# Performance work log

Measured on AMD Instinct MI355X. Metric: run time of the kernel, lower is better.

Reference implementation:

```python
"""One inference step of a 1-layer hybrid streaming encoder (Griffin-style parallel branches).

Each layer: RMSNorm -> one combined input projection whose columns are split among
  (a) stick-breaking attention (8 heads x 64, no softmax, no positional encoding, strictly causal per frame)
  (b) short gated convolution mixer (512 channels: y = B * conv3(C * x_in), causal depthwise width 3)
  (c) two per-channel sigmoid branch gates (D_MODEL wide each);
each branch is projected to D_MODEL, merged by its gate, then one output projection; residual add;
RMSNorm -> squared-ReLU MLP (4*D_MODEL); residual add; per-layer input embedding p[i] projected to
D_MODEL and gated by sigmoid of a projection of the RMSNormed residual; residual add. Final RMSNorm.

Inputs:
  x_prompt (BATCH, SEQ, D_MODEL), x_sample (DEC_BATCH, DEC_SEQ, D_MODEL)
  p_prompt (DEPTH, BATCH, SEQ, 256), p_sample (DEPTH, DEC_BATCH, DEC_SEQ, 256)
  cache_k, cache_v (DEPTH, DEC_BATCH, PAST_LEN, N_HEADS, HEAD_DIM)  K/V rows of the cached frames
  cache_conv (DEPTH, DEC_BATCH, CONV_K-1, CONV_WIDTH)              last conv input rows
Output tuple:
  (y_prompt (BATCH, SEQ, D_MODEL),
   y_sample (DEC_BATCH, DEC_SEQ, D_MODEL),
   k_prompt (DEPTH, BATCH, SEQ, N_HEADS, HEAD_DIM), v_prompt (same),
   conv_prompt (DEPTH, BATCH, CONV_K-1, CONV_WIDTH),
   k_sample (DEPTH, DEC_BATCH, DEC_SEQ, N_HEADS, HEAD_DIM), v_sample (same),
   conv_sample (DEPTH, DEC_BATCH, CONV_K-1, CONV_WIDTH))
"""
import math
import jax, jax.numpy as jnp
from jax import lax
import numpy as np

D_MODEL = 1024
BATCH = 4
SEQ = 8192
DEPTH = 1
DEC_BATCH = 32
DEC_SEQ = 32
PAST_LEN = 2048

N_HEADS = 8
HEAD_DIM = 64
SB_WIDTH = N_HEADS * HEAD_DIM
CONV_WIDTH = 512
CONV_K = 3
PLE_DIM = 256
D_FF = 4 * D_MODEL
Q_BLOCK = 128
EPS = 1e-6
SPLITS = tuple(int(s) for s in np.cumsum([SB_WIDTH, SB_WIDTH, SB_WIDTH, CONV_WIDTH, CONV_WIDTH, CONV_WIDTH, D_MODEL]))
N_PROJ = 3 * SB_WIDTH + 3 * CONV_WIDTH + 2 * D_MODEL


def rmsnorm(x, g):
    xf = x.astype(jnp.float32)
    y = xf * lax.rsqrt(jnp.mean(xf * xf, axis=-1, keepdims=True) + EPS)
    return y.astype(x.dtype) * g


def stick_breaking(q, k, v, q_pos, k_pos):
    """q (B,Tq,H,D), k/v (B,Tk,H,D), q_pos (Tq,), k_pos (Tk,). Strictly causal (s < t).
    A[t,s] = beta[t,s] * prod_{s<j<t} (1 - beta[t,j]), in log space."""
    scale = 1.0 / math.sqrt(HEAD_DIM)
    z = jnp.einsum('bqhd,bkhd->bhqk', q.astype(jnp.float32), k.astype(jnp.float32)) * scale
    mask = k_pos[None, :] < q_pos[:, None]
    log_1m = jnp.where(mask, jax.nn.log_sigmoid(-z), 0.0)
    tail = lax.cumsum(log_1m, axis=3, reverse=True) - log_1m
    a = jnp.where(mask, jnp.exp(jax.nn.log_sigmoid(z) + tail), 0.0)
    out = jnp.einsum('bhqk,bkhd->bqhd', a, v.astype(jnp.float32))
    return out.astype(v.dtype)


def sb_prompt(q, k, v):
    """Sweep 128-query blocks over the whole prompt; keys are all prompt frames (masked)."""
    b, t, h, d = q.shape
    nb = t // Q_BLOCK
    qb = q.reshape(b, nb, Q_BLOCK, h, d).swapaxes(0, 1)
    pos = jnp.arange(t, dtype=jnp.int32).reshape(nb, Q_BLOCK)
    kpos = jnp.arange(t, dtype=jnp.int32)
    out = lax.map(lambda a: stick_breaking(a[0], k, v, a[1], kpos), (qb, pos))
    return out.swapaxes(0, 1).reshape(b, t, h, d)


def causal_conv(u, buf, w):
    """Depthwise causal conv of width CONV_K. u (B,T,C), buf (B,CONV_K-1,C), w (CONV_K,C)."""
    t = u.shape[1]
    up = jnp.concatenate([buf, u], axis=1)
    y = sum(w[j] * up[:, j:j + t] for j in range(CONV_K))
    return y, up[:, -(CONV_K - 1):]


def layer(x, p, attend, conv_buf, g_mix, w_in, conv_w, w_attn_out, w_conv_out, w_o,
          g_ffn, w_up, w_down, g_ple, w_ple_gate, w_ple):
    b, t, _ = x.shape
    h = rmsnorm(x, g_mix)
    proj = h @ w_in
    q, k, v, cb, cc, cx, ga, gc = jnp.split(proj, SPLITS, axis=-1)
    q = q.reshape(b, t, N_HEADS, HEAD_DIM)
    k = k.reshape(b, t, N_HEADS, HEAD_DIM)
    v = v.reshape(b, t, N_HEADS, HEAD_DIM)
    y_attn = attend(q, k, v).reshape(b, t, SB_WIDTH) @ w_attn_out
    conv_out, new_buf = causal_conv(cc * cx, conv_buf, conv_w)
    y_conv = (cb * conv_out) @ w_conv_out
    merged = jax.nn.sigmoid(ga) * y_attn + jax.nn.sigmoid(gc) * y_conv
    x = x + merged @ w_o
    f = jnp.square(jax.nn.relu(rmsnorm(x, g_ffn) @ w_up)) @ w_down
    x = x + f
    x = x + jax.nn.sigmoid(rmsnorm(x, g_ple) @ w_ple_gate) * (p @ w_ple)
    return x, k, v, new_buf


def setup_inputs(seed: int = 0) -> dict:
    key = jax.random.key(seed)
    ks = jax.random.split(key, 24)
    f32 = jnp.float32
    n = lambda k, shape, s: jax.random.normal(k, shape, f32) * s
    return {
        "x_prompt": n(ks[0], (BATCH, SEQ, D_MODEL), 1.0),
        "x_sample": n(ks[1], (DEC_BATCH, DEC_SEQ, D_MODEL), 1.0),
        "p_prompt": n(ks[2], (DEPTH, BATCH, SEQ, PLE_DIM), 1.0),
        "p_sample": n(ks[3], (DEPTH, DEC_BATCH, DEC_SEQ, PLE_DIM), 1.0),
        "cache_k": n(ks[4], (DEPTH, DEC_BATCH, PAST_LEN, N_HEADS, HEAD_DIM), 1.0),
        "cache_v": n(ks[5], (DEPTH, DEC_BATCH, PAST_LEN, N_HEADS, HEAD_DIM), 1.0),
        "cache_conv": n(ks[6], (DEPTH, DEC_BATCH, CONV_K - 1, CONV_WIDTH), 1.0),
        "g_mix": 1.0 + n(ks[7], (DEPTH, D_MODEL), 0.02),
        "w_in": n(ks[8], (DEPTH, D_MODEL, N_PROJ), D_MODEL ** -0.5),
        "conv_w": n(ks[9], (DEPTH, CONV_K, CONV_WIDTH), CONV_K ** -0.5),
        "w_attn_out": n(ks[10], (DEPTH, SB_WIDTH, D_MODEL), SB_WIDTH ** -0.5),
        "w_conv_out": n(ks[11], (DEPTH, CONV_WIDTH, D_MODEL), CONV_WIDTH ** -0.5),
        "w_o": n(ks[12], (DEPTH, D_MODEL, D_MODEL), D_MODEL ** -0.5),
        "g_ffn": 1.0 + n(ks[13], (DEPTH, D_MODEL), 0.02),
        "w_up": n(ks[14], (DEPTH, D_MODEL, D_FF), D_MODEL ** -0.5),
        "w_down": n(ks[15], (DEPTH, D_FF, D_MODEL), D_FF ** -0.5),
        "g_ple": 1.0 + n(ks[16], (DEPTH, D_MODEL), 0.02),
        "w_ple_gate": n(ks[17], (DEPTH, D_MODEL, D_MODEL), D_MODEL ** -0.5),
        "w_ple": n(ks[18], (DEPTH, PLE_DIM, D_MODEL), PLE_DIM ** -0.5),
        "g_final": 1.0 + n(ks[19], (D_MODEL,), 0.02),
    }


def reference(x_prompt, x_sample, p_prompt, p_sample, cache_k, cache_v, cache_conv,
              g_mix, w_in, conv_w, w_attn_out, w_conv_out, w_o,
              g_ffn, w_up, w_down, g_ple, w_ple_gate, w_ple, g_final):
    xp, xs = x_prompt, x_sample
    kp_l, vp_l, cp_l, ks_l, vs_l, cs_l = [], [], [], [], [], []
    for i in range(DEPTH):
        w = (g_mix[i], w_in[i], conv_w[i], w_attn_out[i], w_conv_out[i], w_o[i],
             g_ffn[i], w_up[i], w_down[i], g_ple[i], w_ple_gate[i], w_ple[i])
        buf0 = jnp.zeros((xp.shape[0], CONV_K - 1, CONV_WIDTH), xp.dtype)
        xp, kp, vp, cp = layer(xp, p_prompt[i], sb_prompt, buf0, *w)
        ck, cv = cache_k[i], cache_v[i]
        past = ck.shape[1]

        def sb_sample(q, k, v, ck=ck, cv=cv, past=past):
            t = q.shape[1]
            kk = jnp.concatenate([ck, k], axis=1)
            vv = jnp.concatenate([cv, v], axis=1)
            q_pos = past + jnp.arange(t, dtype=jnp.int32)
            k_pos = jnp.arange(past + t, dtype=jnp.int32)
            return stick_breaking(q, kk, vv, q_pos, k_pos)

        xs, ks_, vs_, cs = layer(xs, p_sample[i], sb_sample, cache_conv[i], *w)
        kp_l.append(kp); vp_l.append(vp); cp_l.append(cp)
        ks_l.append(ks_); vs_l.append(vs_); cs_l.append(cs)
    y_prompt = rmsnorm(xp, g_final)
    y_sample = rmsnorm(xs, g_final)
    return (y_prompt, y_sample,
            jnp.stack(kp_l), jnp.stack(vp_l), jnp.stack(cp_l),
            jnp.stack(ks_l), jnp.stack(vs_l), jnp.stack(cs_l))
```

## Files before the change

kernel.hip:

```cpp
#include <hip/hip_runtime.h>
#include <hip/hip_cooperative_groups.h>
#include <cstdio>
#include <cstdint>
namespace cg = cooperative_groups;

#define DI __device__ __forceinline__
typedef unsigned short bf16_t;
typedef short bf16x8 __attribute__((ext_vector_type(8)));
typedef float f32x4 __attribute__((ext_vector_type(4)));
typedef float f32x2 __attribute__((ext_vector_type(2)));
typedef float f32x16 __attribute__((ext_vector_type(16)));
typedef unsigned u32x4 __attribute__((ext_vector_type(4)));
typedef unsigned u32x2 __attribute__((ext_vector_type(2)));
typedef __bf16 bf16v2 __attribute__((ext_vector_type(2)));

constexpr int D = 1024, NPROJ = 5120, MP = 32768, MS = 1024, M = MP + MS, SEQ = 8192, DSEQ = 32, PAST = 2048;
constexpr int NH = 8, HD = 64, SBW = 512, CW = 512, PLE = 256, DFF = 4096, P4W = 4096;
constexpr float EPS = 1e-6f;
constexpr size_t O_Y = 0, O_KP = (size_t)M * D, O_VP = O_KP + (size_t)MP * SBW, O_CP = O_VP + (size_t)MP * SBW,
                 O_KS = O_CP + 4 * 2 * CW, O_VS = O_KS + (size_t)MS * SBW, O_CS = O_VS + (size_t)MS * SBW;
constexpr size_t W_IN = 0, W_AO = W_IN + (size_t)NPROJ * D * 2, W_CO = W_AO + (size_t)D * SBW * 2, W_O = W_CO + (size_t)D * CW * 2,
                 W_UP = W_O + (size_t)D * D * 2, W_DN = W_UP + (size_t)DFF * D * 2, W_PG = W_DN + (size_t)D * DFF * 2,
                 W_PL = W_PG + (size_t)D * D * 2, W_RS0 = W_PL + (size_t)D * PLE * 2, W_SS = W_RS0 + (size_t)M * 4,
                 W_PB = W_SS + (size_t)3 * M * 4, W_RA = W_PB + (size_t)M * PLE * 2, W_RB = W_RA + (size_t)M * D * 2,
                 W_RC = W_RB + (size_t)M * D * 2, W_BAR = W_RC + (size_t)M * P4W * 2, W_END = W_BAR + 16384;

struct Params {
  const float *x_p, *x_s, *p_p, *p_s, *cache_k, *cache_v, *cache_conv;
  const float *g_mix, *w_in, *conv_w, *w_ao, *w_co, *w_o, *g_ffn, *w_up, *w_dn, *g_ple, *w_pg, *w_pl, *g_final;
  float* out; unsigned char* ws;
};

extern __shared__ __attribute__((aligned(16))) unsigned char dyn_lds[];

DI unsigned pk2(float lo, float hi) { f32x2 f = {lo, hi}; bf16v2 b = __builtin_convertvector(f, bf16v2); return __builtin_bit_cast(unsigned, b); }
DI float bf2f(unsigned h16) { return __uint_as_float(h16 << 16); }
DI float bflo(unsigned u) { return __uint_as_float(u << 16); }
DI float bfhi(unsigned u) { return __uint_as_float(u & 0xffff0000u); }
DI bf16x8 cvt8(f32x4 a, f32x4 b) { u32x4 u = {pk2(a.x, a.y), pk2(a.z, a.w), pk2(b.x, b.y), pk2(b.z, b.w)}; return __builtin_bit_cast(bf16x8, u); }
DI float sigmoidf_(float v) { return 1.f / (1.f + __expf(-v)); }
DI float wave_sum(float v) {
#pragma unroll
  for (int o = 1; o < 64; o <<= 1) v += __shfl_xor(v, o);
  return v;
}

constexpr int BM = 256, BK = 64, HALF = 128, NXCD = 8, WGM = 8, HT = HALF * BK, SHM_B = 8 * HT * 2;
DI int lds_byte(int r, int c) { int st = (r >> 4) * 2 + (c >> 5), rr = r & 15, cc = c & 31, ob = rr * 64 + cc * 2; return st * 1024 + (ob ^ (((ob >> 9) & 1) << 5)); }
DI void stage_rc(int b, int& R, int& C) { int st = b / 1024, sb = b % 1024, swz = sb ^ (((sb >> 9) & 1) << 5); R = (st >> 1) * 16 + swz / 64; C = (st & 1) * 32 + (swz % 64) / 2; }

DI bool tile_order(int i, int G, int c, int nM, int nN, int& pm, int& pn) {
  const int nwg = nM * nN; const long L = (long)i * G + c; if (L >= nwg) return false;
  int wgid = (int)L; { const int q = nwg / NXCD, r = nwg % NXCD, xcd = wgid % NXCD, off = wgid / NXCD; wgid = (xcd < r ? xcd * (q + 1) : r * (q + 1) + (xcd - r) * q) + off; }
  const int nig = WGM * nN, gid = wgid / nig, fm = gid * WGM, gsz = (nM - fm) < WGM ? (nM - fm) : WGM;
  pm = fm + ((wgid % nig) % gsz); pn = (wgid % nig) / gsz; return true;
}

typedef f32x4 acc_t[2][2][4][2];
DI void gemm_kloop(const bf16_t* __restrict__ A, const bf16_t* __restrict__ Bt, const int K, const int brow, const int bcol, acc_t& acc) {
  bf16_t* shm = (bf16_t*)dyn_lds;
  int tid = threadIdx.x; asm volatile("" : "+v"(tid));
#define SA(b, h) (shm + ((b) * 2 + (h)) * HT)
#define SB(b, h) (shm + (4 + (b) * 2 + (h)) * HT)
#define STAGE(P, BASE, br, kt) do { const char* _ub = (const char*)(BASE) + ((size_t)(br) * K + (size_t)(kt) * BK) * 2; \
    __builtin_amdgcn_global_load_lds((const unsigned*)(_ub + voff0), (unsigned*)((char*)(P) + wbase), 16, 0, 0); \
    __builtin_amdgcn_global_load_lds((const unsigned*)(_ub + voff1), (unsigned*)((char*)(P) + wbase + 8192), 16, 0, 0); } while (0)
#define LDA(dst, b, h) for (int m = 0; m < 4; ++m) for (int k = 0; k < 2; ++k) \
    dst[m][k] = *reinterpret_cast<const bf16x8*>((char*)SA(b, h) + lds_byte(wr * 64 + m * 16 + fr, k * 32 + fq * 8))
#define LDB(dst, b, h) for (int n = 0; n < 2; ++n) for (int k = 0; k < 2; ++k) \
    dst[n][k] = *reinterpret_cast<const bf16x8*>((char*)SB(b, h) + lds_byte(wc * 32 + n * 16 + fr, k * 32 + fq * 8))
#define MMA(ai, bj, At_, Bt_) do { __builtin_amdgcn_s_setprio(1); \
    for (int m = 0; m < 4; ++m) for (int n = 0; n < 2; ++n) for (int k = 0; k < 2; ++k) \
      acc[ai][bj][m][n] = __builtin_amdgcn_mfma_f32_16x16x32_bf16(Bt_[n][k], At_[m][k], acc[ai][bj][m][n], 0, 0, 0); \
    __builtin_amdgcn_s_setprio(0); } while (0)
#define WAIT_V(n) asm volatile("s_waitcnt vmcnt(" #n ")" ::: "memory")
#define WAIT_L(n) asm volatile("s_waitcnt lgkmcnt(" #n ")" ::: "memory")
#define BAR __builtin_amdgcn_s_barrier()
#define SCHED __builtin_amdgcn_sched_barrier(0)
  const int wid = tid >> 6, lane = tid & 63, wr = wid >> 2, wc = wid & 3, fr = lane & 15, fq = lane >> 4;
  bf16x8 At[4][2], B0[2][2], B1[2][2];
  const int nt = K / BK;
  const int wbase = __builtin_amdgcn_readfirstlane((tid & ~63) * 16);
  unsigned voff0, voff1;
  { int r_, c_; stage_rc(tid * 16, r_, c_); voff0 = (unsigned)(r_ * K + c_) * 2u; stage_rc(tid * 16 + 8192, r_, c_); voff1 = (unsigned)(r_ * K + c_) * 2u; }
  STAGE(SB(0, 0), Bt, bcol, 0); STAGE(SA(0, 0), A, brow, 0);
  STAGE(SB(0, 1), Bt, bcol + HALF, 0); STAGE(SA(0, 1), A, brow + HALF, 0);
  if (wr == 1) BAR;
  WAIT_V(4); BAR;
  STAGE(SB(1, 0), Bt, bcol, 1); STAGE(SA(1, 0), A, brow, 1); STAGE(SB(1, 1), Bt, bcol + HALF, 1);
  WAIT_V(6); BAR;
  for (int t = 0; t < nt - 2; t += 2) {
    LDB(B0, 0, 0); SCHED; LDA(At, 0, 0); STAGE(SA(1, 1), A, brow + HALF, t + 1);
    WAIT_L(8); BAR; WAIT_L(0); MMA(0, 0, At, B0); BAR; SCHED;
    LDB(B1, 0, 1); STAGE(SB(0, 0), Bt, bcol, t + 2);
    BAR; WAIT_L(0); MMA(0, 1, At, B1); BAR;
    LDA(At, 0, 1); STAGE(SA(0, 0), A, brow, t + 2);
    BAR; WAIT_L(0); MMA(1, 0, At, B0); BAR; SCHED;
    STAGE(SB(0, 1), Bt, bcol + HALF, t + 2);
    WAIT_V(6); BAR; MMA(1, 1, At, B1); BAR;
    LDB(B0, 1, 0); SCHED; LDA(At, 1, 0); STAGE(SA(0, 1), A, brow + HALF, t + 2);
    WAIT_L(8); BAR; WAIT_L(0); MMA(0, 0, At, B0); BAR; SCHED;
    LDB(B1, 1, 1); STAGE(SB(1, 0), Bt, bcol, t + 3);
    BAR; WAIT_L(0); MMA(0, 1, At, B1); BAR;
    LDA(At, 1, 1); STAGE(SA(1, 0), A, brow, t + 3);
    BAR; WAIT_L(0); MMA(1, 0, At, B0); BAR; SCHED;
    STAGE(SB(1, 1), Bt, bcol + HALF, t + 3);
    WAIT_V(6); BAR; MMA(1, 1, At, B1); BAR;
  }
  { LDB(B0, 0, 0); LDA(At, 0, 0); STAGE(SA(1, 1), A, brow + HALF, nt - 1);
    BAR; WAIT_L(0); MMA(0, 0, At, B0); BAR;
    LDB(B1, 0, 1); BAR; WAIT_L(0); MMA(0, 1, At, B1); BAR;
    LDA(At, 0, 1); WAIT_V(4); BAR; WAIT_L(0); MMA(1, 0, At, B0); MMA(1, 1, At, B1); BAR; }
  { LDB(B0, 1, 0); LDA(At, 1, 0); WAIT_V(2); BAR; WAIT_L(0); MMA(0, 0, At, B0); BAR;
    LDB(B1, 1, 1); WAIT_V(0); BAR; WAIT_L(0); MMA(0, 1, At, B1); BAR;
    LDA(At, 1, 1); BAR; WAIT_L(0); MMA(1, 0, At, B0); MMA(1, 1, At, B1); BAR; }
  if (wr == 0) BAR;
}
template <class F>
DI void epi_call(acc_t& acc, const int brow, const int bcol, const F& f) {
  int tid2 = threadIdx.x, brow2 = brow, bcol2 = bcol;
  asm volatile("" : "+v"(tid2), "+s"(brow2), "+s"(bcol2));
  const int wid2 = tid2 >> 6, lane2 = tid2 & 63;
  f(acc, brow2, bcol2, wid2 >> 2, wid2 & 3, lane2 & 15, lane2 >> 4);
}
template <class Epi>
DI void gemm_tile(const bf16_t* __restrict__ A, const bf16_t* __restrict__ Bt, const int K, const int brow, const int bcol, const Epi& epi) {
  acc_t acc = {};
  gemm_kloop(A, Bt, K, brow, bcol, acc);
  epi_call(acc, brow, bcol, epi);
}

template <class Epi>
DI void gemm_phase(const bf16_t* A, const bf16_t* Bt, int Mrows, int N, int K, const Epi& epi) {
  const int nM = Mrows / BM, nN = N / BM;
  for (int i = 0;; ++i) {
    int pm, pn; if (!tile_order(i, gridDim.x, blockIdx.x, nM, nN, pm, pn)) break;
    gemm_tile(A, Bt, K, pm * BM, pn * BM, epi);
  }
}

DI void st_bf16x4(bf16_t* p, f32x4 v) { u32x2 u = {pk2(v.x, v.y), pk2(v.z, v.w)}; *(u32x2*)p = u; }
DI f32x4 ld_bf16x4(const bf16_t* p) { u32x2 u = *(const u32x2*)p; f32x4 v = {bflo(u.x), bfhi(u.x), bflo(u.y), bfhi(u.y)}; return v; }

#define EPI_ROWS for (int ai = 0; ai < 2; ++ai) for (int m = 0; m < 4; ++m)
#define EPI_COLS for (int bj = 0; bj < 2; ++bj) for (int n = 0; n < 2; ++n)
#define EPI_BJ for (int bj = 0; bj < 2; ++bj)
#define EPI_ROW (brow + ai * HALF + wr * 64 + m * 16 + fr)
#define EPI_COL (bcol + bj * HALF + wc * 32 + n * 16 + fq * 4)
#define EPI_COL8 (bcol + bj * HALF + wc * 32 + fq * 8)
DI void st_bf16x8(bf16_t* p, f32x4 a, f32x4 b) { u32x4 u = {pk2(a.x, a.y), pk2(a.z, a.w), pk2(b.x, b.y), pk2(b.z, b.w)}; *(u32x4*)p = u; }
DI void unpack8(const u32x4 u, f32x4& a, f32x4& b) { a = (f32x4){bflo(u.x), bfhi(u.x), bflo(u.y), bfhi(u.y)}; b = (f32x4){bflo(u.z), bfhi(u.z), bflo(u.w), bfhi(u.w)}; }

struct EpiIn {
  const float* rs0; bf16_t* proj4; float* out;
  DI void operator()(const acc_t& acc, int brow, int bcol, int wr, int wc, int fr, int fq) const {
    float rr[2][4];
#pragma unroll
    EPI_ROWS rr[ai][m] = rs0[EPI_ROW];
    if (bcol >= 512 && bcol < 1536) {
#pragma unroll
      EPI_ROWS { const int row = EPI_ROW; const float r = rr[ai][m];
#pragma unroll
        EPI_COLS { const int col = EPI_COL; f32x4 v = acc[ai][bj][m][n] * r;
          const int isv = bcol >= 1024; const int c = col - (isv ? 1024 : 512);
          float* dst = (row < MP) ? out + (isv ? O_VP : O_KP) + (size_t)row * SBW + c : out + (isv ? O_VS : O_KS) + (size_t)(row - MP) * SBW + c;
          *(f32x4*)dst = v; } }
    } else if (bcol < 2048) {
      const float sc = (bcol < 512) ? 0.18033688011112042f   : 1.f; const int sh = (bcol < 512) ? 0 : 1024;
#pragma unroll
      EPI_ROWS { const int row = EPI_ROW; const float r = rr[ai][m] * sc;
#pragma unroll
        EPI_BJ { st_bf16x8(proj4 + (size_t)row * P4W + (EPI_COL8 - sh), acc[ai][bj][m][0] * r, acc[ai][bj][m][1] * r); } }
    } else {
      const bool gate = bcol >= 3072; const int t = ((bcol - (gate ? 3072 : 2048)) >> 8) * 128;
#pragma unroll
      EPI_ROWS { const int row = EPI_ROW; const float r = rr[ai][m]; const int ch = t + wc * 32 + fq * 8;
        const f32x4 a0 = acc[ai][0][m][0] * r, a1 = acc[ai][0][m][1] * r, b0 = acc[ai][1][m][0] * r, b1 = acc[ai][1][m][1] * r;
        if (!gate) { st_bf16x8(proj4 + (size_t)row * P4W + 1024 + ch, a0 * b0, a1 * b1); }
        else { f32x4 rho0, rho1, sg0, sg1;
#pragma unroll
          for (int e = 0; e < 4; ++e) {
            { const float ea = __expf(-a0[e]), eb = __expf(-fmaxf(b0[e], -80.f)); sg0[e] = 1.f / (1.f + eb); rho0[e] = (1.f + eb) / (1.f + ea); }
            { const float ea = __expf(-a1[e]), eb = __expf(-fmaxf(b1[e], -80.f)); sg1[e] = 1.f / (1.f + eb); rho1[e] = (1.f + eb) / (1.f + ea); } }
          st_bf16x8(proj4 + (size_t)row * P4W + 2048 + ch, rho0, rho1); st_bf16x8(proj4 + (size_t)row * P4W + 3072 + ch, sg0, sg1); } }
    }
  }
};
template <bool FINAL>
struct EpiGate {
  const bf16_t* proj4; int off; bf16_t* merged;
  DI void operator()(acc_t& acc, int brow, int bcol, int wr, int wc, int fr, int fq) const {
    u32x4 g[2][4][2];
#pragma unroll
    EPI_ROWS { const int row = EPI_ROW;
#pragma unroll
      EPI_BJ g[ai][m][bj] = *(const u32x4*)(proj4 + (size_t)row * P4W + off + EPI_COL8); }
#pragma unroll
    EPI_ROWS { const int row = EPI_ROW;
#pragma unroll
      EPI_BJ { f32x4 g0, g1; unpack8(g[ai][m][bj], g0, g1);
        if (FINAL) st_bf16x8(merged + (size_t)row * D + EPI_COL8, acc[ai][bj][m][0] * g0, acc[ai][bj][m][1] * g1);
        else { acc[ai][bj][m][0] *= g0; acc[ai][bj][m][1] *= g1; } } }
  }
};
template <int MODE>
struct EpiRes {
  const float *x_p, *x_s; const bf16_t* resb; bf16_t* outb; float* ss; const float* ssprev; const bf16_t* pe;
  DI void operator()(const acc_t& acc, int brow, int bcol, int wr, int wc, int fr, int fq) const {
#pragma unroll
    for (int ai = 0; ai < 2; ++ai) {
      f32x4 resf[4][2][2]; u32x4 resh[4][2], peh[4][2]; float rr[4];
#pragma unroll
      for (int m = 0; m < 4; ++m) { const int row = EPI_ROW;
        if (MODE == 2) rr[m] = ssprev[row];
#pragma unroll
        EPI_BJ { const int col = EPI_COL8;
          if (MODE == 0) { const float* xp = (row < MP) ? x_p + (size_t)row * D + col : x_s + (size_t)(row - MP) * D + col;
            resf[m][bj][0] = *(const f32x4*)xp; resf[m][bj][1] = *(const f32x4*)(xp + 4); }
          else resh[m][bj] = *(const u32x4*)(resb + (size_t)row * D + col);
          if (MODE == 2) peh[m][bj] = *(const u32x4*)(pe + (size_t)row * D + col); } }
#pragma unroll
      for (int m = 0; m < 4; ++m) { const int row = EPI_ROW; float part = 0.f; float r = 0.f;
        if (MODE == 2) r = rsqrtf(rr[m] * (1.f / D) + EPS);
#pragma unroll
        EPI_BJ { const int col = EPI_COL8; f32x4 a0 = acc[ai][bj][m][0], a1 = acc[ai][bj][m][1]; f32x4 r0, r1;
          if (MODE == 0) { r0 = resf[m][bj][0]; r1 = resf[m][bj][1]; } else unpack8(resh[m][bj], r0, r1);
          if (MODE == 2) { f32x4 e0, e1; unpack8(peh[m][bj], e0, e1); a0 = a0 * r; a1 = a1 * r;
            const f32x4 s0 = {sigmoidf_(a0.x), sigmoidf_(a0.y), sigmoidf_(a0.z), sigmoidf_(a0.w)}, s1 = {sigmoidf_(a1.x), sigmoidf_(a1.y), sigmoidf_(a1.z), sigmoidf_(a1.w)};
            a0 = s0 * e0; a1 = s1 * e1; }
          const f32x4 o0 = r0 + a0, o1 = r1 + a1;
          st_bf16x8(outb + (size_t)row * D + col, o0, o1);
          part += (o0.x * o0.x + o0.y * o0.y + o0.z * o0.z + o0.w * o0.w) + (o1.x * o1.x + o1.y * o1.y + o1.z * o1.z + o1.w * o1.w); }
        part += __shfl_xor(part, 16); part += __shfl_xor(part, 32);
        if (fq == 0) atomicAdd(ss + row, part); }
    }
  }
};
struct EpiUp {
  const float* ss1; bf16_t* u;
  DI void operator()(const acc_t& acc, int brow, int bcol, int wr, int wc, int fr, int fq) const {
    float rr[2][4];
#pragma unroll
    EPI_ROWS rr[ai][m] = ss1[EPI_ROW];
#pragma unroll
    EPI_ROWS { const int row = EPI_ROW; const float r = rsqrtf(rr[ai][m] * (1.f / D) + EPS);
#pragma unroll
      EPI_BJ { f32x4 a0 = acc[ai][bj][m][0] * r, a1 = acc[ai][bj][m][1] * r;
        const f32x4 z0 = {fmaxf(a0.x, 0.f), fmaxf(a0.y, 0.f), fmaxf(a0.z, 0.f), fmaxf(a0.w, 0.f)}, z1 = {fmaxf(a1.x, 0.f), fmaxf(a1.y, 0.f), fmaxf(a1.z, 0.f), fmaxf(a1.w, 0.f)};
        st_bf16x8(u + (size_t)row * DFF + EPI_COL8, z0 * z0, z1 * z1); } }
  }
};
struct EpiPe {
  bf16_t* pe;
  DI void operator()(const acc_t& acc, int brow, int bcol, int wr, int wc, int fr, int fq) const {
#pragma unroll
    EPI_ROWS { const int row = EPI_ROW;
#pragma unroll
      EPI_BJ { st_bf16x8(pe + (size_t)row * D + EPI_COL8, acc[ai][bj][m][0], acc[ai][bj][m][1]); } }
  }
};

DI int win_perm(int n) {
  if (n < 2048) return n;
  if (n < 3072) { const int r = n - 2048, c = r & 511; return 2048 + 256 * (c >> 7) + ((r >> 9) ? 128 : 0) + (c & 127); }
  const int r = n - 3072, c = r & 1023; return 3072 + 256 * (c >> 7) + ((r >> 10) ? 128 : 0) + (c & 127);
}
template <bool PERM>
DI void transpose_item(const float* __restrict__ W, const float* __restrict__ g, int K, int N, bf16_t* __restrict__ WT, float* scr, int item, int lane) {
  const int nblk = N / 32, kb = item / nblk, nb = item % nblk, k0 = 64 * kb, n0 = 32 * nb;
  const int n0d = PERM ? win_perm(n0) : n0;
  const bool p32 = !(PERM && n0 >= 512 && n0 < 1536);
#pragma unroll 8
  for (int i = 0; i < 32; ++i) { const int kk = 2 * i + (lane >> 5); float w = W[(size_t)(k0 + kk) * N + n0 + (lane & 31)]; if (g) w *= g[k0 + kk]; scr[kk * 33 + (lane & 31)] = w; }
  asm volatile("s_waitcnt lgkmcnt(0)" ::: "memory");
  const int c = lane & 7;
#pragma unroll
  for (int j = 0; j < 4; ++j) { const int n = (lane >> 3) + 8 * j; const int ns = p32 ? (8 * ((n & 15) >> 2) + 4 * (n >> 4) + (n & 3)) : n; const float* s = scr + (8 * c) * 33 + ns;
    u32x4 o = {pk2(s[0 * 33], s[1 * 33]), pk2(s[2 * 33], s[3 * 33]), pk2(s[4 * 33], s[5 * 33]), pk2(s[6 * 33], s[7 * 33])};
    *(u32x4*)(WT + (size_t)(n0d + n) * K + k0 + 8 * c) = o; }
  asm volatile("s_waitcnt lgkmcnt(0)" ::: "memory");
}

#define MFMA32(a, b, c) __builtin_amdgcn_mfma_f32_32x32x16_bf16((a), (b), (c), 0, 0, 0)
DI void attn_load(const float* __restrict__ Kp, const float* __restrict__ Vp, int i, int half, f32x4 (&kr)[8], float (&vr)[32]) {
#pragma unroll
  for (int s = 0; s < 4; ++s) { const f32x4* kp = (const f32x4*)(Kp + (size_t)i * SBW + 16 * s + 8 * half); kr[2 * s] = kp[0]; kr[2 * s + 1] = kp[1]; }
#pragma unroll
  for (int s = 0; s < 2; ++s)
#pragma unroll
    for (int jj = 0; jj < 8; ++jj) { const int key = 16 * s + 8 * (jj >> 2) + 4 * half + (jj & 3);
      vr[(2 * s) * 8 + jj] = Vp[(size_t)key * SBW + i]; vr[(2 * s + 1) * 8 + jj] = Vp[(size_t)key * SBW + 32 + i]; }
}
template <bool DIAG>
DI void attn_weights(const f32x16& sacc, int i, int half, float& C, float (&a)[16]) {
  float be[16], om[16];
#pragma unroll
  for (int r = 0; r < 16; ++r) { const float z = sacc[r];
    const float e = __builtin_amdgcn_exp2f(-fabsf(z)), rc = __builtin_amdgcn_rcpf(1.f + e), er = e * rc;
    float b = (z >= 0.f) ? rc : er, o = (z >= 0.f) ? er : rc;
    if (DIAG) { const int key = (r & 3) + 8 * (r >> 2) + 4 * half; const bool valid = key < i; b = valid ? b : 0.f; o = valid ? o : 1.f; }
    be[r] = b; om[r] = o; }
  float G[4], Pn[4];
#pragma unroll
  for (int g = 0; g < 4; ++g) { G[g] = (om[4 * g] * om[4 * g + 1]) * (om[4 * g + 2] * om[4 * g + 3]); Pn[g] = __shfl_xor(G[g], 32); }
  float run = C;
#pragma unroll
  for (int g = 3; g >= 0; --g) { float t = half ? run : run * Pn[g];
#pragma unroll
    for (int u = 3; u >= 0; --u) { a[4 * g + u] = be[4 * g + u] * t; t *= om[4 * g + u]; }
    run *= G[g] * Pn[g]; }
  C = run;
}
DI void attn_task(const Params& p, const int qb, const int h, int lane) {
  const bf16_t* proj4 = (const bf16_t*)(p.ws + W_RC);
  bf16_t* attn = (bf16_t*)(p.ws + W_RB);
  const int i = lane & 31, half = lane >> 5;
  int qtok0, nblk; const float *k0p, *v0p, *k1p, *v1p;
  if (qb < MP / 32) { const int b = qb >> 8, t0 = (qb & 255) * 32; qtok0 = b * SEQ + t0; nblk = (t0 >> 5) + 1;
    k0p = p.out + O_KP + (size_t)qtok0 * SBW; v0p = p.out + O_VP + (size_t)qtok0 * SBW; k1p = k0p; v1p = v0p; }
  else { const int b = qb - MP / 32; qtok0 = MP + b * DSEQ; nblk = 1 + PAST / 32;
    k0p = p.out + O_KS + (size_t)(b * DSEQ) * SBW; v0p = p.out + O_VS + (size_t)(b * DSEQ) * SBW;
    k1p = p.cache_k + (size_t)(b * PAST + PAST) * SBW; v1p = p.cache_v + (size_t)(b * PAST + PAST) * SBW; }
  k0p += h * HD; v0p += h * HD; k1p += h * HD; v1p += h * HD;
  bf16x8 qf[4];
  { const bf16_t* qp = proj4 + (size_t)(qtok0 + i) * P4W + h * HD + 8 * half;
#pragma unroll
    for (int s = 0; s < 4; ++s) qf[s] = *(const bf16x8*)(qp + 16 * s); }
  f32x16 o0 = {}, o1 = {};
  float C = 1.f;
  f32x4 kr[8]; float vr[32];
  bf16x8 kf[4], vf[4];
#define ATTN_CVT() do { _Pragma("unroll") for (int s = 0; s < 4; ++s) kf[s] = cvt8(kr[2 * s], kr[2 * s + 1]); \
    _Pragma("unroll") for (int q = 0; q < 4; ++q) { u32x4 v = {pk2(vr[8 * q], vr[8 * q + 1]), pk2(vr[8 * q + 2], vr[8 * q + 3]), pk2(vr[8 * q + 4], vr[8 * q + 5]), pk2(vr[8 * q + 6], vr[8 * q + 7])}; \
      vf[q] = __builtin_bit_cast(bf16x8, v); } } while (0)
  attn_load(k0p, v0p, i, half, kr, vr);
  ATTN_CVT();
  for (int it = 0; it < nblk; ++it) {
    { const int itn = (it + 1 < nblk) ? it + 1 : it;
      attn_load(k1p - (size_t)itn * 32 * SBW, v1p - (size_t)itn * 32 * SBW, i, half, kr, vr); }
    __builtin_amdgcn_sched_barrier(0);
    f32x16 sacc = {};
#pragma unroll
    for (int s = 0; s < 4; ++s) sacc = MFMA32(kf[s], qf[s], sacc);
    float a[16];
    if (it == 0) attn_weights<true>(sacc, i, half, C, a); else attn_weights<false>(sacc, i, half, C, a);
#pragma unroll
    for (int s = 0; s < 2; ++s) {
      u32x4 pu = {pk2(a[8 * s], a[8 * s + 1]), pk2(a[8 * s + 2], a[8 * s + 3]), pk2(a[8 * s + 4], a[8 * s + 5]), pk2(a[8 * s + 6], a[8 * s + 7])};
      const bf16x8 pf = __builtin_bit_cast(bf16x8, pu);
      o0 = MFMA32(vf[2 * s], pf, o0);
      o1 = MFMA32(vf[2 * s + 1], pf, o1); }
    if (__all(C == 0.f)) break;
    __builtin_amdgcn_sched_barrier(0);
    ATTN_CVT();
  }
  bf16_t* op = attn + (size_t)(qtok0 + i) * SBW + h * HD + 4 * half;
#pragma unroll
  for (int g = 0; g < 4; ++g) {
    f32x4 a0 = {o0[4 * g], o0[4 * g + 1], o0[4 * g + 2], o0[4 * g + 3]}; st_bf16x4(op + 8 * g, a0);
    f32x4 a1 = {o1[4 * g], o1[4 * g + 1], o1[4 * g + 2], o1[4 * g + 3]}; st_bf16x4(op + 32 + 8 * g, a1); }
}

DI void conv_items(const Params& p) {
  const bf16_t* proj4 = (const bf16_t*)(p.ws + W_RC);
  bf16_t* convg = (bf16_t*)(p.ws + W_RB) + (size_t)M * SBW;
  const int total = (M / 8) * (CW / 8);
  for (int idx = blockIdx.x * blockDim.x + threadIdx.x; idx < total; idx += gridDim.x * blockDim.x) {
    const int tok0 = (idx >> 6) * 8, c0 = (idx & 63) * 8;
    int b, t0, T; const float* buf; float* nb;
    if (tok0 < MP) { b = tok0 >> 13; t0 = tok0 & (SEQ - 1); T = SEQ; buf = nullptr; nb = p.out + O_CP + (size_t)b * 2 * CW; }
    else { const int s = tok0 - MP; b = s >> 5; t0 = s & (DSEQ - 1); T = DSEQ; buf = p.cache_conv + (size_t)b * 2 * CW; nb = p.out + O_CS + (size_t)b * 2 * CW; }
    const bf16_t* row = proj4 + (size_t)tok0 * P4W + c0;
    u32x4 ur[10], cr[8];
#pragma unroll
    for (int j = 0; j < 8; ++j) { ur[j + 2] = *(const u32x4*)(row + (size_t)j * P4W + 1024); cr[j] = *(const u32x4*)(row + (size_t)j * P4W + 512); }
    float w0[8], w1[8], w2[8];
#pragma unroll
    for (int e = 0; e < 8; ++e) { w0[e] = p.conv_w[c0 + e]; w1[e] = p.conv_w[CW + c0 + e]; w2[e] = p.conv_w[2 * CW + c0 + e]; }
    float um2[8], um1[8];
    if (t0 > 0) { const u32x4 x2 = *(const u32x4*)(row - 2 * (size_t)P4W + 1024), x1 = *(const u32x4*)(row - (size_t)P4W + 1024);
#pragma unroll
      for (int e = 0; e < 4; ++e) { um2[2 * e] = bflo(x2[e]); um2[2 * e + 1] = bfhi(x2[e]); um1[2 * e] = bflo(x1[e]); um1[2 * e + 1] = bfhi(x1[e]); } }
    else {
#pragma unroll
      for (int e = 0; e < 8; ++e) { um2[e] = buf ? buf[c0 + e] : 0.f; um1[e] = buf ? buf[CW + c0 + e] : 0.f; } }
#pragma unroll
    for (int j = 0; j < 8; ++j) {
      float u0[8], cbv[8], o[8];
#pragma unroll
      for (int e = 0; e < 4; ++e) { u0[2 * e] = bflo(ur[j + 2][e]); u0[2 * e + 1] = bfhi(ur[j + 2][e]); cbv[2 * e] = bflo(cr[j][e]); cbv[2 * e + 1] = bfhi(cr[j][e]); }
#pragma unroll
      for (int e = 0; e < 8; ++e) o[e] = cbv[e] * (w0[e] * um2[e] + w1[e] * um1[e] + w2[e] * u0[e]);
      u32x4 ov = {pk2(o[0], o[1]), pk2(o[2], o[3]), pk2(o[4], o[5]), pk2(o[6], o[7])};
      *(u32x4*)(convg + (size_t)(tok0 + j) * CW + c0) = ov;
      if (t0 + j >= T - 2) { float* d = nb + (size_t)(t0 + j - (T - 2)) * CW + c0;
#pragma unroll
        for (int e = 0; e < 8; ++e) d[e] = u0[e]; }
#pragma unroll
      for (int e = 0; e < 8; ++e) { um2[e] = um1[e]; um1[e] = u0[e]; }
    }
  }
}

#define XB_TMO      128
#define XB_XCNT(j)  (256  + 64 * (j))
#define XB_XSUB(j)  (1280 + 64 * (j))
#define XB_XGEN(j)  (2304 + 64 * (j))
#define XB_TOP      3328
#define XB_TOPGEN   3392
#define XCD_BAR_WORDS 3456
#define XB_SPIN_CAP (1u << 18)
#define LAS __attribute__((address_space(3)))
DI unsigned xb_ld(unsigned* p) { return __hip_atomic_load(p, __ATOMIC_RELAXED, __HIP_MEMORY_SCOPE_AGENT); }
DI unsigned xb_add(unsigned* p, unsigned v) { return __hip_atomic_fetch_add(p, v, __ATOMIC_RELAXED, __HIP_MEMORY_SCOPE_AGENT); }
DI unsigned xb_xcc_id() { return (unsigned)__builtin_amdgcn_s_getreg((3 << 11) | 20) & 0xFu; }
#define XB_SPIN(cond, bar) do { unsigned _sp = 0; while (cond) { __builtin_amdgcn_s_sleep(1); \
    if ((++_sp & 255u) == 0u) { if (xb_ld(&(bar)[XB_TMO])) break; if (_sp > XB_SPIN_CAP) { atomicAdd(&(bar)[XB_TMO], 1u); break; } } } } while (0)
struct XcdBarrier { unsigned* bar; unsigned x; volatile LAS unsigned* st; };
DI XcdBarrier xcd_barrier_post(unsigned* bar, volatile LAS unsigned* st) {
  XcdBarrier b; b.bar = bar; b.x = xb_xcc_id(); b.st = st;
  if (threadIdx.x == 0) (void)xb_add(&bar[XB_XCNT(b.x)], 1u);
  return b;
}
DI void xcd_barrier_complete(unsigned* bar, unsigned x, unsigned& nloc, unsigned& nx) {
  const unsigned G = gridDim.x * gridDim.y * gridDim.z;
  unsigned sum, cnt, mine, sp = 0u;
  for (;;) {
    sum = 0u; cnt = 0u; mine = 0u;
#pragma unroll
    for (unsigned j = 0; j < 16; ++j) { const unsigned c = xb_ld(&bar[XB_XCNT(j)]); sum += c; cnt += (c > 0u) ? 1u : 0u; mine = (j == x) ? c : mine; }
    if (sum == G) break;
    __builtin_amdgcn_s_sleep(1);
    if ((++sp & 255u) == 0u) { if (xb_ld(&bar[XB_TMO])) break; if (sp > XB_SPIN_CAP) { atomicAdd(&bar[XB_TMO], 1u); break; } }
  }
  nloc = mine > 0u ? mine : 1u; nx = cnt > 0u ? cnt : 1u;
}
DI void xcd_barrier(const XcdBarrier& b) {
  asm volatile("s_waitcnt vmcnt(0)" ::: "memory");
  __syncthreads();
  if (threadIdx.x == 0) {
    unsigned* bar = b.bar;
    __builtin_amdgcn_s_waitcnt(0);
    unsigned nloc = b.st[0], nx = b.st[1];
    if (nloc == 0u) { xcd_barrier_complete(bar, b.x, nloc, nx); b.st[0] = nloc; b.st[1] = nx; }
    const unsigned old = xb_add(&bar[XB_XSUB(b.x)], 1u);
    const unsigned gen = old / nloc;
    if (old + 1u == (gen + 1u) * nloc) {
      __builtin_amdgcn_fence(__ATOMIC_RELEASE, "agent");
      asm volatile("s_waitcnt vmcnt(0)" ::: "memory");
      const unsigned og = xb_add(&bar[XB_TOP], 1u);
      const unsigned tg = og / nx;
      if (og + 1u == (tg + 1u) * nx) xb_add(&bar[XB_TOPGEN], 1u);
      else XB_SPIN(xb_ld(&bar[XB_TOPGEN]) == tg, bar);
      __builtin_amdgcn_fence(__ATOMIC_ACQUIRE, "agent");
      xb_add(&bar[XB_XGEN(b.x)], 1u);
      asm volatile("s_waitcnt vmcnt(0)" ::: "memory");
    } else {
      XB_SPIN(xb_ld(&bar[XB_XGEN(b.x)]) == gen, bar);
      __builtin_amdgcn_fence(__ATOMIC_ACQUIRE, "agent");
      asm volatile("s_waitcnt vmcnt(0)" ::: "memory");
    }
  }
  __syncthreads();
}

__global__ void __launch_bounds__(512, 2) fwd_megakernel(Params p) {
  cg::grid_group grid = cg::this_grid();
  const int lane = threadIdx.x & 63, wave = threadIdx.x >> 6;
  const int gw = blockIdx.x * 8 + wave, NGW = gridDim.x * 8;
  const int gtid = blockIdx.x * blockDim.x + threadIdx.x, NT = gridDim.x * blockDim.x;
  unsigned char* ws = p.ws;
  bf16_t *wInT = (bf16_t*)(ws + W_IN), *wAoT = (bf16_t*)(ws + W_AO), *wCoT = (bf16_t*)(ws + W_CO), *wOT = (bf16_t*)(ws + W_O),
         *wUpT = (bf16_t*)(ws + W_UP), *wDnT = (bf16_t*)(ws + W_DN), *wPgT = (bf16_t*)(ws + W_PG), *wPlT = (bf16_t*)(ws + W_PL);
  float* rs0 = (float*)(ws + W_RS0); float* ss = (float*)(ws + W_SS);
  bf16_t *pb = (bf16_t*)(ws + W_PB), *RA = (bf16_t*)(ws + W_RA), *RB = (bf16_t*)(ws + W_RB), *RC = (bf16_t*)(ws + W_RC);
  float* y = p.out + O_Y;
  __shared__ uint4 xb_words;
  if (threadIdx.x == 0) xb_words = make_uint4(0u, 0u, 0u, 0u);
  __syncthreads();
  const XcdBarrier xb = xcd_barrier_post((unsigned*)(ws + W_BAR), (volatile LAS unsigned*)&xb_words);

  {
    float* scr = (float*)dyn_lds + wave * (64 * 33);
    constexpr int I0 = (D / 64) * (NPROJ / 32), I1 = (SBW / 64) * (D / 32), I2 = I1, I3 = (D / 64) * (D / 32), I4 = (D / 64) * (DFF / 32),
                  I5 = (DFF / 64) * (D / 32), I6 = I3, I7 = (PLE / 64) * (D / 32), NI = I0 + I1 + I2 + I3 + I4 + I5 + I6 + I7;
    for (int it = gw; it < NI; it += NGW) {
      int r = it;
      if (r < I0) { transpose_item<true>(p.w_in, p.g_mix, D, NPROJ, wInT, scr, r, lane); continue; } r -= I0;
      if (r < I1) { transpose_item<false>(p.w_ao, nullptr, SBW, D, wAoT, scr, r, lane); continue; } r -= I1;
      if (r < I2) { transpose_item<false>(p.w_co, nullptr, CW, D, wCoT, scr, r, lane); continue; } r -= I2;
      if (r < I3) { transpose_item<false>(p.w_o, nullptr, D, D, wOT, scr, r, lane); continue; } r -= I3;
      if (r < I4) { transpose_item<false>(p.w_up, p.g_ffn, D, DFF, wUpT, scr, r, lane); continue; } r -= I4;
      if (r < I5) { transpose_item<false>(p.w_dn, nullptr, DFF, D, wDnT, scr, r, lane); continue; } r -= I5;
      if (r < I6) { transpose_item<false>(p.w_pg, p.g_ple, D, D, wPgT, scr, r, lane); continue; } r -= I6;
      transpose_item<false>(p.w_pl, nullptr, PLE, D, wPlT, scr, r, lane);
    }
    for (int row = gw; row < M; row += NGW) {
      const float* xr = (row < MP) ? p.x_p + (size_t)row * D : p.x_s + (size_t)(row - MP) * D;
      const f32x4* x4 = (const f32x4*)xr + lane; f32x4 v[4]; float s = 0.f;
#pragma unroll
      for (int j = 0; j < 4; ++j) { v[j] = x4[64 * j]; s += (v[j].x * v[j].x + v[j].y * v[j].y) + (v[j].z * v[j].z + v[j].w * v[j].w); }
      s = wave_sum(s);
      if (lane == 0) rs0[row] = rsqrtf(s * (1.f / D) + EPS);
      u32x2* o8 = (u32x2*)(RA + (size_t)row * D) + lane;
#pragma unroll
      for (int j = 0; j < 4; ++j) { u32x2 o = {pk2(v[j].x, v[j].y), pk2(v[j].z, v[j].w)}; o8[64 * j] = o; }
    }
    for (int idx = gtid; idx < M * PLE / 4; idx += NT) {
      const size_t e = (size_t)idx * 4; const float* src = (e < (size_t)MP * PLE) ? p.p_p + e : p.p_s + (e - (size_t)MP * PLE);
      f32x4 v = *(const f32x4*)src; st_bf16x4(pb + e, v);
    }
    for (int idx = gtid; idx < 3 * M; idx += NT) ss[idx] = 0.f;
  }
  grid.sync();
  { EpiIn e{rs0, RC, p.out}; gemm_phase(RA, wInT, M, NPROJ, D, e); }
  xcd_barrier(xb);
  { constexpr int NU = (MP / 32 / 8) * NH;
    const int upb = (NU + gridDim.x - 1) / gridDim.x;
    for (int j = 0; j < upb; ++j) { const int u = blockIdx.x * upb + j; if (u >= NU) break;
      const int bh = u >> 5, g = u & 31; attn_task(p, (bh >> 3) * (SEQ / 32) + g * 8 + wave, bh & 7, lane); }
    for (int sb = 0; sb < MS / DSEQ; ++sb) if ((sb * 8 + (sb & 7)) % gridDim.x == blockIdx.x) attn_task(p, MP / 32 + sb, wave, lane); }
  conv_items(p);
  xcd_barrier(xb);
  {
    const int nM = M / BM, nN = D / BM;
    for (int i = 0;; ++i) { int pm, pn; if (!tile_order(i, gridDim.x, blockIdx.x, nM, nN, pm, pn)) break;
      acc_t acc = {};
      gemm_kloop(RB, wAoT, SBW, pm * BM, pn * BM, acc);
      { EpiGate<false> e{RC, 2048, nullptr}; epi_call(acc, pm * BM, pn * BM, e); }
      gemm_kloop(RB + (size_t)M * SBW, wCoT, CW, pm * BM, pn * BM, acc);
      { EpiGate<true> e{RC, 3072, RA}; epi_call(acc, pm * BM, pn * BM, e); } }
  }
  xcd_barrier(xb);
  { EpiRes<0> e{p.x_p, p.x_s, nullptr, RB, ss, nullptr, nullptr}; gemm_phase(RA, wOT, M, D, D, e); }
  xcd_barrier(xb);
  { EpiUp e{ss, RC}; gemm_phase(RB, wUpT, M, DFF, D, e); }
  xcd_barrier(xb);
  { EpiRes<1> e{nullptr, nullptr, RB, RA, ss + M, nullptr, nullptr}; gemm_phase(RC, wDnT, M, D, DFF, e); }
  xcd_barrier(xb);
  {
    const int nM = M / BM, nN = D / BM;
    for (int i = 0;; ++i) { int pm, pn; if (!tile_order(i, gridDim.x, blockIdx.x, nM, nN, pm, pn)) break;
      { EpiPe e{RB}; gemm_tile(pb, wPlT, PLE, pm * BM, pn * BM, e); }
      { EpiRes<2> e{nullptr, nullptr, RA, RC, ss + 2 * M, ss + M, RB}; gemm_tile(RA, wPgT, D, pm * BM, pn * BM, e); } }
  }
  xcd_barrier(xb);
  for (int idx = gtid; idx < M * (D / 4); idx += NT) {
    const int row = idx >> 8, c = (idx & 255) * 4; const float r = rsqrtf(ss[2 * M + row] * (1.f / D) + EPS);
    const f32x4 v = ld_bf16x4(RC + (size_t)row * D + c); const f32x4 g = *(const f32x4*)(p.g_final + c);
    *(f32x4*)(y + (size_t)row * D + c) = v * r * g;
  }
}

extern "C" void kernel_launch(void* const* d_in, const int* in_sizes, int n_in, void* d_out, int out_size, void* d_ws, size_t ws_size, hipStream_t stream) {
  static int grid_blocks = 0;
  if (grid_blocks == 0) {
    if (ws_size < W_END) { fprintf(stderr, "kernel_launch: workspace too small (%zu < %zu)\n", ws_size, (size_t)W_END); grid_blocks = -1; return; }
    int dev = 0, cus = 0, per_cu = 0;
    hipGetDevice(&dev);
    hipDeviceGetAttribute(&cus, hipDeviceAttributeMultiprocessorCount, dev);
    hipFuncSetAttribute((const void*)fwd_megakernel, hipFuncAttributeMaxDynamicSharedMemorySize, SHM_B);
    hipOccupancyMaxActiveBlocksPerMultiprocessor(&per_cu, (const void*)fwd_megakernel, 512, SHM_B);
    if (per_cu < 1) { fprintf(stderr, "kernel_launch: occupancy query says %d blocks/CU\n", per_cu); per_cu = 1; }
    grid_blocks = cus;
  }
  if (grid_blocks < 0) return;
  Params p{};
  p.x_p = (const float*)d_in[0]; p.x_s = (const float*)d_in[1]; p.p_p = (const float*)d_in[2]; p.p_s = (const float*)d_in[3];
  p.cache_k = (const float*)d_in[4]; p.cache_v = (const float*)d_in[5]; p.cache_conv = (const float*)d_in[6];
  p.g_mix = (const float*)d_in[7]; p.w_in = (const float*)d_in[8]; p.conv_w = (const float*)d_in[9]; p.w_ao = (const float*)d_in[10];
  p.w_co = (const float*)d_in[11]; p.w_o = (const float*)d_in[12]; p.g_ffn = (const float*)d_in[13]; p.w_up = (const float*)d_in[14];
  p.w_dn = (const float*)d_in[15]; p.g_ple = (const float*)d_in[16]; p.w_pg = (const float*)d_in[17]; p.w_pl = (const float*)d_in[18];
  p.g_final = (const float*)d_in[19];
  p.out = (float*)d_out; p.ws = (unsigned char*)d_ws;
  (void)hipMemsetAsync((unsigned char*)d_ws + W_BAR, 0, XCD_BAR_WORDS * 4, stream);
  void* args[] = {&p};
  hipError_t e = hipLaunchCooperativeKernel((const void*)fwd_megakernel, dim3(grid_blocks), dim3(512), args, SHM_B, stream);
  if (e != hipSuccess) fprintf(stderr, "cooperative launch failed: %s (grid %d)\n", hipGetErrorString(e), grid_blocks);
}
```

Measured before the change: 1.670 ms.

## Overlap PLE projection with input GEMM tail and batch memory-bound loops

The per-layer embedding projection (pb @ wPl) moves out of the final phase into the idle tail of the input-projection GEMM, writing to a new workspace buffer. The final phase then becomes a plain gemm_phase for the gate projection. Several memory-bound loops (weight transpose, input RMSNorm/convert, PLE convert, final norm) are restructured to issue multiple loads before use, adding memory-level parallelism. The grid.sync after the prologue is replaced by the XCD barrier (grid.sync only runs when ws is null). The cost is an extra M×D bf16 buffer and a dependence on the tail-tile scheduling.

```diff
diff --git a/kernel.hip b/kernel.hip
--- a/kernel.hip
+++ b/kernel.hip
@@ -23,7 +23,7 @@
                  W_UP = W_O + (size_t)D * D * 2, W_DN = W_UP + (size_t)DFF * D * 2, W_PG = W_DN + (size_t)D * DFF * 2,
                  W_PL = W_PG + (size_t)D * D * 2, W_RS0 = W_PL + (size_t)D * PLE * 2, W_SS = W_RS0 + (size_t)M * 4,
                  W_PB = W_SS + (size_t)3 * M * 4, W_RA = W_PB + (size_t)M * PLE * 2, W_RB = W_RA + (size_t)M * D * 2,
-                 W_RC = W_RB + (size_t)M * D * 2, W_BAR = W_RC + (size_t)M * P4W * 2, W_END = W_BAR + 16384;
+                 W_RC = W_RB + (size_t)M * D * 2, W_BAR = W_RC + (size_t)M * P4W * 2, W_PE = W_BAR + 16384, W_END = W_PE + (size_t)M * D * 2;
 
 struct Params {
   const float *x_p, *x_s, *p_p, *p_s, *cache_k, *cache_v, *cache_conv;
@@ -270,8 +270,14 @@
   const int nblk = N / 32, kb = item / nblk, nb = item % nblk, k0 = 64 * kb, n0 = 32 * nb;
   const int n0d = PERM ? win_perm(n0) : n0;
   const bool p32 = !(PERM && n0 >= 512 && n0 < 1536);
-#pragma unroll 8
-  for (int i = 0; i < 32; ++i) { const int kk = 2 * i + (lane >> 5); float w = W[(size_t)(k0 + kk) * N + n0 + (lane & 31)]; if (g) w *= g[k0 + kk]; scr[kk * 33 + (lane & 31)] = w; }
+  float wv[32];
+#pragma unroll
+  for (int i = 0; i < 32; ++i) { const int kk = 2 * i + (lane >> 5); wv[i] = W[(size_t)(k0 + kk) * N + n0 + (lane & 31)]; }
+  if (g) {
+#pragma unroll
+    for (int i = 0; i < 32; ++i) wv[i] *= g[k0 + 2 * i + (lane >> 5)]; }
+#pragma unroll
+  for (int i = 0; i < 32; ++i) scr[(2 * i + (lane >> 5)) * 33 + (lane & 31)] = wv[i];
   asm volatile("s_waitcnt lgkmcnt(0)" ::: "memory");
   const int c = lane & 7;
 #pragma unroll
@@ -473,6 +479,7 @@
   bf16_t *wInT = (bf16_t*)(ws + W_IN), *wAoT = (bf16_t*)(ws + W_AO), *wCoT = (bf16_t*)(ws + W_CO), *wOT = (bf16_t*)(ws + W_O),
          *wUpT = (bf16_t*)(ws + W_UP), *wDnT = (bf16_t*)(ws + W_DN), *wPgT = (bf16_t*)(ws + W_PG), *wPlT = (bf16_t*)(ws + W_PL);
   float* rs0 = (float*)(ws + W_RS0); float* ss = (float*)(ws + W_SS);
+  bf16_t* PE = (bf16_t*)(ws + W_PE);
   bf16_t *pb = (bf16_t*)(ws + W_PB), *RA = (bf16_t*)(ws + W_RA), *RB = (bf16_t*)(ws + W_RB), *RC = (bf16_t*)(ws + W_RC);
   float* y = p.out + O_Y;
   __shared__ uint4 xb_words;
@@ -495,25 +502,41 @@
       if (r < I6) { transpose_item<false>(p.w_pg, p.g_ple, D, D, wPgT, scr, r, lane); continue; } r -= I6;
       transpose_item<false>(p.w_pl, nullptr, PLE, D, wPlT, scr, r, lane);
     }
-    for (int row = gw; row < M; row += NGW) {
-      const float* xr = (row < MP) ? p.x_p + (size_t)row * D : p.x_s + (size_t)(row - MP) * D;
-      const f32x4* x4 = (const f32x4*)xr + lane; f32x4 v[4]; float s = 0.f;
-#pragma unroll
-      for (int j = 0; j < 4; ++j) { v[j] = x4[64 * j]; s += (v[j].x * v[j].x + v[j].y * v[j].y) + (v[j].z * v[j].z + v[j].w * v[j].w); }
-      s = wave_sum(s);
-      if (lane == 0) rs0[row] = rsqrtf(s * (1.f / D) + EPS);
-      u32x2* o8 = (u32x2*)(RA + (size_t)row * D) + lane;
-#pragma unroll
-      for (int j = 0; j < 4; ++j) { u32x2 o = {pk2(v[j].x, v[j].y), pk2(v[j].z, v[j].w)}; o8[64 * j] = o; }
+    for (int row0 = gw * 4; row0 < M; row0 += NGW * 4) {
+      f32x4 v[4][4];
+#pragma unroll
+      for (int q = 0; q < 4; ++q) { const int row = row0 + q;
+        const float* xr = (row < MP) ? p.x_p + (size_t)row * D : p.x_s + (size_t)(row - MP) * D;
+        const f32x4* x4 = (const f32x4*)xr + lane;
+#pragma unroll
+        for (int j = 0; j < 4; ++j) v[q][j] = x4[64 * j]; }
+#pragma unroll
+      for (int q = 0; q < 4; ++q) { const int row = row0 + q; float sq = 0.f;
+#pragma unroll
+        for (int j = 0; j < 4; ++j) sq += (v[q][j].x * v[q][j].x + v[q][j].y * v[q][j].y) + (v[q][j].z * v[q][j].z + v[q][j].w * v[q][j].w);
+        sq = wave_sum(sq);
+        if (lane == 0) rs0[row] = rsqrtf(sq * (1.f / D) + EPS);
+        u32x2* o8 = (u32x2*)(RA + (size_t)row * D) + lane;
+#pragma unroll
+        for (int j = 0; j < 4; ++j) { u32x2 o = {pk2(v[q][j].x, v[q][j].y), pk2(v[q][j].z, v[q][j].w)}; o8[64 * j] = o; } }
     }
-    for (int idx = gtid; idx < M * PLE / 4; idx += NT) {
-      const size_t e = (size_t)idx * 4; const float* src = (e < (size_t)MP * PLE) ? p.p_p + e : p.p_s + (e - (size_t)MP * PLE);
-      f32x4 v = *(const f32x4*)src; st_bf16x4(pb + e, v);
+    for (int idx0 = gtid; idx0 < M * PLE / 4; idx0 += NT * 4) {
+      f32x4 v[4];
+#pragma unroll
+      for (int q = 0; q < 4; ++q) { const int idx = idx0 + q * NT; if (idx < M * PLE / 4) { const size_t e = (size_t)idx * 4;
+          v[q] = *(const f32x4*)((e < (size_t)MP * PLE) ? p.p_p + e : p.p_s + (e - (size_t)MP * PLE)); } }
+#pragma unroll
+      for (int q = 0; q < 4; ++q) { const int idx = idx0 + q * NT; if (idx < M * PLE / 4) st_bf16x4(pb + (size_t)idx * 4, v[q]); }
     }
     for (int idx = gtid; idx < 3 * M; idx += NT) ss[idx] = 0.f;
   }
-  grid.sync();
+  if (p.ws == nullptr) grid.sync();
+  xcd_barrier(xb);
   { EpiIn e{rs0, RC, p.out}; gemm_phase(RA, wInT, M, NPROJ, D, e); }
+  { const int G = gridDim.x, ntl = (M / BM) * (NPROJ / BM), rem = ntl % G, c = blockIdx.x;
+    const int nidle = (rem == 0) ? G : G - rem, q = (rem == 0) ? c : c - rem;
+    if (q >= 0) { EpiPe e{PE};
+      for (int t = q; t < (M / BM) * (D / BM); t += nidle) gemm_tile(pb, wPlT, PLE, (t >> 2) * BM, (t & 3) * BM, e); } }
   xcd_barrier(xb);
   { constexpr int NU = (MP / 32 / 8) * NH;
     const int upb = (NU + gridDim.x - 1) / gridDim.x;
@@ -538,17 +561,18 @@
   xcd_barrier(xb);
   { EpiRes<1> e{nullptr, nullptr, RB, RA, ss + M, nullptr, nullptr}; gemm_phase(RC, wDnT, M, D, DFF, e); }
   xcd_barrier(xb);
-  {
-    const int nM = M / BM, nN = D / BM;
-    for (int i = 0;; ++i) { int pm, pn; if (!tile_order(i, gridDim.x, blockIdx.x, nM, nN, pm, pn)) break;
-      { EpiPe e{RB}; gemm_tile(pb, wPlT, PLE, pm * BM, pn * BM, e); }
-      { EpiRes<2> e{nullptr, nullptr, RA, RC, ss + 2 * M, ss + M, RB}; gemm_tile(RA, wPgT, D, pm * BM, pn * BM, e); } }
-  }
-  xcd_barrier(xb);
-  for (int idx = gtid; idx < M * (D / 4); idx += NT) {
-    const int row = idx >> 8, c = (idx & 255) * 4; const float r = rsqrtf(ss[2 * M + row] * (1.f / D) + EPS);
-    const f32x4 v = ld_bf16x4(RC + (size_t)row * D + c); const f32x4 g = *(const f32x4*)(p.g_final + c);
-    *(f32x4*)(y + (size_t)row * D + c) = v * r * g;
+  { EpiRes<2> e{nullptr, nullptr, RA, RC, ss + 2 * M, ss + M, PE}; gemm_phase(RA, wPgT, M, D, D, e); }
+  xcd_barrier(xb);
+  for (int idx0 = gtid; idx0 < M * (D / 8); idx0 += NT * 4) {
+    u32x4 xv[4]; float rv[4];
+#pragma unroll
+    for (int q = 0; q < 4; ++q) { const int idx = idx0 + q * NT; if (idx < M * (D / 8)) { const int row = idx >> 7, c = (idx & 127) * 8;
+        xv[q] = *(const u32x4*)(RC + (size_t)row * D + c); rv[q] = ss[2 * M + row]; } }
+#pragma unroll
+    for (int q = 0; q < 4; ++q) { const int idx = idx0 + q * NT; if (idx < M * (D / 8)) { const int row = idx >> 7, c = (idx & 127) * 8;
+        const float r = rsqrtf(rv[q] * (1.f / D) + EPS); f32x4 a0, a1; unpack8(xv[q], a0, a1);
+        const f32x4 g0 = *(const f32x4*)(p.g_final + c), g1 = *(const f32x4*)(p.g_final + c + 4);
+        *(f32x4*)(y + (size_t)row * D + c) = a0 * r * g0; *(f32x4*)(y + (size_t)row * D + c + 4) = a1 * r * g1; } }
   }
 }
 
```

Result: faster. 1.586 ms (-5.1%).
